# Kernel tuning notes

Hardware: AMD Instinct MI355X
Metric: run time of the kernel (lower is better)

## Reference

```python
"""Hybrid bidirectional encoder layer (parallel head groups, Hymba-style) applied to two request groups with shared weights.

Inputs:
  x_prompt (BATCH, SEQ, D_MODEL), x_sample (DEC_BATCH, DEC_SEQ, D_MODEL)
  c_prompt (BATCH, D_MODEL), c_sample (DEC_BATCH, D_MODEL)  per-sequence conditioning vectors
  weights stacked over DEPTH layers.
Outputs: (y_prompt (BATCH, SEQ, D_MODEL), y_sample (DEC_BATCH, DEC_SEQ, D_MODEL)).

Per layer: adaLN(c) -> shift/scale/gate; h = RMSNorm_pre(x)*(1+scale)+shift; one combined input
projection split into [pool | q | k | v | gate]; branch A = multi-scale centred mean pooling minus token,
per-group linear, per-channel scale; branch B = bidirectional retention (forward + backward chunkwise
scans with separate learned multi-scale decays, rotary q/k, per-head group norm); concat * SiLU(gate);
one output projection; RMSNorm_post; x + gate * post.
"""
import jax, jax.numpy as jnp
from jax import lax
import numpy as np

D_MODEL = 1024
BATCH = 8
SEQ = 8192
DEPTH = 1
DEC_BATCH = 8
DEC_SEQ = 4096

D_MIX = 2 * D_MODEL
D_POOL = D_MIX // 2
D_RET = D_MIX - D_POOL
POOL_WINDOWS = (2, 4, 8, 16)
N_POOL_GROUPS = len(POOL_WINDOWS)
POOL_GROUP = D_POOL // N_POOL_GROUPS
N_RET_HEADS = 8
RET_HEAD_DIM = D_RET // N_RET_HEADS
CHUNK = 128
ROPE_BASE = 10000.0
NORM_EPS = 1e-6
D_IN = D_POOL + 3 * D_RET + D_MIX


def rms_norm(x, g):
    xf = x.astype(jnp.float32)
    y = xf * lax.rsqrt(jnp.mean(xf * xf, axis=-1, keepdims=True) + NORM_EPS)
    return (y * g.astype(jnp.float32)).astype(x.dtype)


def multiscale_pool(u, w_grp, scale):
    """u: (B, S, D_POOL) -> (B, S, D_POOL) float32. Centred mean over [t-w/2, t+w/2) minus token."""
    B, S, _ = u.shape
    uf = u.astype(jnp.float32).reshape(B, S, N_POOL_GROUPS, POOL_GROUP)
    cs = jnp.concatenate([jnp.zeros((B, 1, N_POOL_GROUPS, POOL_GROUP), jnp.float32),
                          jnp.cumsum(uf, axis=1)], axis=1)
    t = np.arange(S)
    outs = []
    for g, w in enumerate(POOL_WINDOWS):
        lo = np.clip(t - w // 2, 0, S)
        hi = np.clip(t + w // 2, 0, S)
        csg = cs[:, :, g]
        win_sum = jnp.take(csg, hi, axis=1) - jnp.take(csg, lo, axis=1)
        mean = win_sum / jnp.asarray(hi - lo, jnp.float32)[None, :, None]
        outs.append(mean - uf[:, :, g])
    p = jnp.stack(outs, axis=2)
    p = jnp.einsum('bsgc,gcd->bsgd', p, w_grp.astype(jnp.float32)).reshape(B, S, D_POOL)
    return p * scale.astype(jnp.float32)


def rope(x, pos):
    """x: (B, H, S, d) float32, pos: (S,) float32."""
    half = x.shape[-1] // 2
    freqs = ROPE_BASE ** (-jnp.arange(half, dtype=jnp.float32) / half)
    ang = pos[:, None] * freqs[None, :]
    cos, sin = jnp.cos(ang), jnp.sin(ang)
    x1, x2 = x[..., :half], x[..., half:]
    return jnp.concatenate([x1 * cos - x2 * sin, x2 * cos + x1 * sin], axis=-1)


def log_decay(a):
    """gamma = 1 - 2^-a per head; returns log gamma (float32)."""
    return jnp.log1p(-jnp.exp2(-a.astype(jnp.float32)))


def chunk_retention(q, k, v, log_gamma, strict):
    """Chunkwise-recurrent retention o_t = sum_{s<=t (or s<t)} gamma^{t-s} (q_t.k_s) v_s.
    q, k, v: (B, H, S, d) float32; log_gamma: (H,)."""
    B, H, S, d = q.shape
    n = S // CHUNK
    to_chunks = lambda t: jnp.moveaxis(t.reshape(B, H, n, CHUNK, d), 2, 0)
    idx = jnp.arange(CHUNK, dtype=jnp.float32)
    diff = idx[:, None] - idx[None, :]
    mask = diff > 0 if strict else diff >= 0
    lg = log_gamma[:, None, None]
    D = jnp.where(mask[None], jnp.exp(jnp.where(mask, diff, 0.0)[None] * lg), 0.0)
    q_decay = jnp.exp((idx + 1.0)[None, :] * log_gamma[:, None])[..., None]
    k_decay = jnp.exp((CHUNK - 1.0 - idx)[None, :] * log_gamma[:, None])[..., None]
    chunk_decay = jnp.exp(CHUNK * log_gamma)[:, None, None]

    def step(state, inp):
        qc, kc, vc = inp
        inner = jnp.einsum('bhid,bhjd->bhij', qc, kc) * D
        o = (jnp.einsum('bhij,bhjv->bhiv', inner, vc)
             + jnp.einsum('bhid,bhdv->bhiv', qc * q_decay, state))
        state = state * chunk_decay + jnp.einsum('bhjd,bhjv->bhdv', kc * k_decay, vc)
        return state, o

    state0 = jnp.zeros((B, H, d, d), jnp.float32)
    _, o = lax.scan(step, state0, (to_chunks(q), to_chunks(k), to_chunks(v)))
    return jnp.moveaxis(o, 0, 2).reshape(B, H, S, d)


def bidir_retention(q, k, v, dec_f, dec_b):
    """q, k, v: (B, S, D_RET) -> (B, S, D_RET) float32."""
    B, S, _ = q.shape
    heads = lambda t: t.reshape(B, S, N_RET_HEADS, RET_HEAD_DIM).transpose(0, 2, 1, 3).astype(jnp.float32)
    pos = jnp.arange(S, dtype=jnp.float32)
    qh = rope(heads(q), pos)
    kh = rope(heads(k), pos) * (RET_HEAD_DIM ** -0.5)
    vh = heads(v)
    rev = lambda t: jnp.flip(t, axis=2)
    o_f = chunk_retention(qh, kh, vh, log_decay(dec_f), strict=False)
    o_b = rev(chunk_retention(rev(qh), rev(kh), rev(vh), log_decay(dec_b), strict=True))
    o = o_f + o_b
    mu = jnp.mean(o, axis=-1, keepdims=True)
    var = jnp.mean(jnp.square(o - mu), axis=-1, keepdims=True)
    o = (o - mu) * lax.rsqrt(var + NORM_EPS)
    return o.transpose(0, 2, 1, 3).reshape(B, S, D_RET)


def encoder_layer(x, c, ada_w, ada_b, g_pre, g_post, w_in, pool_w, pool_scale, dec_f, dec_b, w_out):
    mod = jnp.einsum('bd,de->be', jax.nn.silu(c), ada_w) + ada_b
    shift, scale, gate = jnp.split(mod, 3, axis=-1)
    h = rms_norm(x, g_pre) * (1.0 + scale[:, None, :]) + shift[:, None, :]
    proj = jnp.einsum('bsd,de->bse', h, w_in)
    u_pool, q, k, v, z = jnp.split(
        proj, [D_POOL, D_POOL + D_RET, D_POOL + 2 * D_RET, D_POOL + 3 * D_RET], axis=-1)
    y_pool = multiscale_pool(u_pool, pool_w, pool_scale)
    y_ret = bidir_retention(q, k, v, dec_f, dec_b)
    y = jnp.concatenate([y_pool, y_ret], axis=-1) * jax.nn.silu(z.astype(jnp.float32))
    out = jnp.einsum('bse,ed->bsd', y.astype(x.dtype), w_out)
    return x + gate[:, None, :] * rms_norm(out, g_post)


def setup_inputs(seed: int = 0) -> dict:
    key = jax.random.key(seed)
    ks = jax.random.split(key, 16)
    f32 = jnp.float32
    nrm = lambda k, shape, s: jax.random.normal(k, shape, f32) * s
    base_decay = 5.0 + jnp.arange(N_RET_HEADS, dtype=f32)
    return {
        "x_prompt": nrm(ks[0], (BATCH, SEQ, D_MODEL), 1.0),
        "x_sample": nrm(ks[1], (DEC_BATCH, DEC_SEQ, D_MODEL), 1.0),
        "c_prompt": nrm(ks[2], (BATCH, D_MODEL), 1.0),
        "c_sample": nrm(ks[3], (DEC_BATCH, D_MODEL), 1.0),
        "ada_w": nrm(ks[4], (DEPTH, D_MODEL, 3 * D_MODEL), D_MODEL ** -0.5),
        "ada_b": nrm(ks[5], (DEPTH, 3 * D_MODEL), 0.02),
        "norm_pre": 1.0 + nrm(ks[6], (DEPTH, D_MODEL), 0.02),
        "norm_post": 1.0 + nrm(ks[7], (DEPTH, D_MODEL), 0.02),
        "w_in": nrm(ks[8], (DEPTH, D_MODEL, D_IN), D_MODEL ** -0.5),
        "pool_w": nrm(ks[9], (DEPTH, N_POOL_GROUPS, POOL_GROUP, POOL_GROUP), POOL_GROUP ** -0.5),
        "pool_scale": 1.0 + nrm(ks[10], (DEPTH, D_POOL), 0.02),
        "ret_decay_fwd": base_decay[None, :] + nrm(ks[11], (DEPTH, N_RET_HEADS), 0.1),
        "ret_decay_bwd": base_decay[None, :] + nrm(ks[12], (DEPTH, N_RET_HEADS), 0.1),
        "w_out": nrm(ks[13], (DEPTH, D_MIX, D_MODEL), D_MIX ** -0.5),
    }


def reference(x_prompt, x_sample, c_prompt, c_sample, ada_w, ada_b, norm_pre, norm_post,
              w_in, pool_w, pool_scale, ret_decay_fwd, ret_decay_bwd, w_out):
    y_prompt = x_prompt
    y_sample = x_sample
    for l in range(DEPTH):
        params = (ada_w[l], ada_b[l], norm_pre[l], norm_post[l], w_in[l], pool_w[l],
                  pool_scale[l], ret_decay_fwd[l], ret_decay_bwd[l], w_out[l])
        y_prompt = encoder_layer(y_prompt, c_prompt, *params)
        y_sample = encoder_layer(y_sample, c_sample, *params)
    return (y_prompt, y_sample)
```

## Files before the change

### kernel.hip

```cpp
#include <hip/hip_runtime.h>
#include <hip/hip_cooperative_groups.h>
#include <cstdio>
#include <cstdint>
namespace cg = cooperative_groups;

#define LAS __attribute__((address_space(3)))
typedef unsigned short bf16_t;
typedef short bf16x8 __attribute__((ext_vector_type(8)));
typedef float f32x4 __attribute__((ext_vector_type(4)));
typedef unsigned u32x4 __attribute__((ext_vector_type(4)));
typedef unsigned u32x2 __attribute__((ext_vector_type(2)));

constexpr int NTHR = 512, NWAVES = 8;
constexpr int DM = 1024, DIN = 6144, DMIX = 2048;
constexpr int T_P = 65536, T_S = 32768, T_ALL = 98304, S_P = 8192, S_S = 4096;
constexpr float EPS = 1e-6f;
constexpr size_t MiB = 1u << 20;
constexpr size_t WS_MOD = 0;
constexpr size_t WS_WIN = 1 * MiB;
constexpr size_t WS_WOUT = 13 * MiB;
constexpr size_t WS_PART = 17 * MiB;
constexpr size_t WS_H = 24 * MiB;
constexpr size_t WS_U = 216 * MiB;
constexpr size_t WS_Q = 408 * MiB;
// ... 74 lines not shown
        const bool has_next = S.next(ui + 1, nxt);
        const char* nA = has_next ? nxt.a : cA; const char* nB = has_next ? nxt.b : cB;
        for (int t = 0; t < nt; t += 2) {
            const bool last = (t == nt - 2);
            const char* a1 = cA + (size_t)(t + 1) * kstep;
            const char* a2 = last ? nA : cA + (size_t)(t + 2) * kstep; const char* b2 = last ? nB : cB + (size_t)(t + 2) * kstep;
            const char* a3 = a2 + kstep; const char* b3 = b2 + kstep;
            PG8_LDB(B0, 0, 0); PG8_LDB(B1, 0, 1); PG8_SCHED; PG8_LDA(At, 0, 0); PG8_STAGE(PG8_SA(1, 1), a1 + hstep, voffA);
            PG8_WAIT_V(8); PG8_WAIT_L(0); PG8_BAR; PG8_MMA(0, 0, At, B0); PG8_MMA(0, 1, At, B1); PG8_BAR; PG8_SCHED;
            PG8_LDA(At, 0, 1); PG8_STAGE(PG8_SB(0, 0), b2, voffB); PG8_STAGE(PG8_SB(0, 1), b2 + hstep, voffB); PG8_STAGE(PG8_SA(0, 0), a2, voffA);
            PG8_WAIT_V(8); PG8_WAIT_L(0); PG8_BAR; PG8_MMA(1, 0, At, B0); PG8_MMA(1, 1, At, B1); PG8_BAR; PG8_SCHED;
            PG8_LDB(B0, 1, 0); PG8_LDB(B1, 1, 1); PG8_SCHED; PG8_LDA(At, 1, 0); PG8_STAGE(PG8_SA(0, 1), a2 + hstep, voffA);
            PG8_WAIT_V(8); PG8_WAIT_L(0); PG8_BAR; PG8_MMA(0, 0, At, B0); PG8_MMA(0, 1, At, B1); PG8_BAR; PG8_SCHED;
            PG8_LDA(At, 1, 1); PG8_STAGE(PG8_SB(1, 0), b3, voffB); PG8_STAGE(PG8_SB(1, 1), b3 + hstep, voffB); PG8_STAGE(PG8_SA(1, 0), a3, voffA);
            PG8_WAIT_V(8); PG8_WAIT_L(0); PG8_BAR; PG8_MMA(1, 0, At, B0); PG8_MMA(1, 1, At, B1); PG8_BAR; PG8_SCHED;
        }
        if (wr == 0) PG8_BAR;
        E(acc, cur, wr, wc, fr, fq);
        if (!has_next) break;
#pragma unroll
        for (int a = 0; a < 2; ++a)
#pragma unroll
            for (int b = 0; b < 2; ++b)
#pragma unroll
                for (int m = 0; m < 4; ++m)
#pragma unroll
                    for (int n = 0; n < 2; ++n) acc[a][b][m][n] = (f32x4){0.f, 0.f, 0.f, 0.f};
        cur = nxt; cA = nA; cB = nB; ++ui;
        if (wr == 1) PG8_BAR;
    }
    PG8_WAIT_V(0);
    PG8_BAR;
#undef PG8_SA
#undef PG8_SB
#undef PG8_STAGE
#undef PG8_LDA
#undef PG8_LDB
#undef PG8_MMA
#undef PG8_WAIT_V
#undef PG8_WAIT_L
#undef PG8_BAR
#undef PG8_SCHED
}
}

struct Args { const float* in[14]; float* out; unsigned char* ws; int ph_lo, ph_hi; };

struct Ctx {
    const float *xp, *xs, *cp, *cs, *ada_w, *ada_b, *g_pre, *g_post, *w_in, *pool_w, *pool_scale, *dec_f, *dec_b, *w_out;
    float* out; unsigned char* ws;
    float* mod; bf16_t *WinT, *WoutT; float* part; bf16_t *H, *U, *Q, *Kb, *VT, *Z, *KV, *OUTB;
    int tid, lane, wave, G, bid;
};
__device__ __forceinline__ const float* x_row(const Ctx& F, int m) { return m < T_P ? F.xp + (size_t)m * DM : F.xs + (size_t)(m - T_P) * DM; }

__device__ __forceinline__ int colmap(int rho) {
    const int pn = rho >> 8;
    if (pn < 4 || pn >= 12) return rho;
    const int s = rho & 255, bj = s >> 7, sp = s & 127;
    return 1024 * (pn >> 2) + (2 * (pn & 3) + (sp >> 6)) * 128 + 64 * bj + (sp & 63);
}
__device__ __forceinline__ void p0_write_tile(bf16_t* WT, int Kdst, int row0, int k0, LAS float* scr, int lane) {
    asm volatile("s_waitcnt lgkmcnt(0)" ::: "memory");
    const int c = lane & 7;
#pragma unroll
    for (int j = 0; j < 4; ++j) { const int n = (lane >> 3) + 8 * j; const LAS float* s = scr + (8 * c) * 33 + n;
        u32x4 o; o.x = pk_bf16(s[0 * 33], s[1 * 33]); o.y = pk_bf16(s[2 * 33], s[3 * 33]); o.z = pk_bf16(s[4 * 33], s[5 * 33]); o.w = pk_bf16(s[6 * 33], s[7 * 33]);
        *(u32x4*)(WT + (size_t)(row0 + n) * Kdst + k0 + 8 * c) = o; }
    asm volatile("s_waitcnt lgkmcnt(0)" ::: "memory");
}
__device__ __forceinline__ void p0_transpose_item(const float* W, int N, int k0, int n0src, bf16_t* WT, int Kdst, int row0, LAS float* scr, int lane) {
#pragma unroll 8
    for (int i = 0; i < 32; ++i) { const int kk = 2 * i + (lane >> 5); scr[kk * 33 + (lane & 31)] = W[(size_t)(k0 + kk) * N + n0src + (lane & 31)]; }
    p0_write_tile(WT, Kdst, row0, k0, scr, lane);
}
__device__ __forceinline__ void p0_fold_item(const Ctx& F, int item, LAS float* scr, int lane) {
    const int kb = item >> 5, nb = item & 31, k0 = 64 * kb, rho0 = 32 * nb, g = rho0 >> 8, d0 = rho0 & 255;
    const int kl = lane >> 3, dg = lane & 7;
    f32x4 acc[8];
#pragma unroll
    for (int q = 0; q < 8; ++q) acc[q] = (f32x4){0.f, 0.f, 0.f, 0.f};
    const float* pw0 = F.pool_w + (size_t)g * 65536 + d0 + 4 * dg;
    const float* wi0 = F.w_in + (size_t)(k0 + kl) * DIN + g * 256;
    for (int c = 0; c < 256; c += 4) {
        f32x4 pw[4];
#pragma unroll
        for (int cc = 0; cc < 4; ++cc) pw[cc] = *(const f32x4*)(pw0 + (size_t)(c + cc) * 256);
#pragma unroll
        for (int q = 0; q < 8; ++q) { const f32x4 wv = *(const f32x4*)(wi0 + (size_t)(8 * q) * DIN + c);
            acc[q] += wv.x * pw[0] + wv.y * pw[1] + wv.z * pw[2] + wv.w * pw[3]; }
    }
#pragma unroll
    for (int q = 0; q < 8; ++q)
#pragma unroll
        for (int e = 0; e < 4; ++e) scr[(kl + 8 * q) * 33 + 4 * dg + e] = acc[q][e];
    p0_write_tile(F.WinT, DM, rho0, k0, scr, lane);
}
__device__ __forceinline__ void p0_prologue(const Ctx& F, LAS unsigned char* lds) {
    LAS float* scr = (LAS float*)(lds + F.wave * 16384);
    if (F.bid < 48) {
        LAS float* sv = scr; LAS float* red = (LAS float*)(lds + F.wave * 16384 + 12288);
        const int kw0 = 128 * F.wave;
        for (int idx = F.lane; idx < 2048; idx += 64) { const int r = idx >> 7, kk = idx & 127;
            const float c = r < 8 ? F.cp[r * DM + kw0 + kk] : F.cs[(r - 8) * DM + kw0 + kk]; sv[idx] = silu_f(c); }
        asm volatile("s_waitcnt lgkmcnt(0)" ::: "memory");
        float a16[16];
#pragma unroll
        for (int r = 0; r < 16; ++r) a16[r] = 0.f;
        const float* wp = F.ada_w + (size_t)kw0 * 3072 + 64 * F.bid + F.lane;
        for (int kk = 0; kk < 128; ++kk) { const float wv = wp[(size_t)kk * 3072];
#pragma unroll
            for (int r = 0; r < 16; ++r) a16[r] += sv[r * 128 + kk] * wv; }
#pragma unroll
        for (int r = 0; r < 16; ++r) red[r * 64 + F.lane] = a16[r];
        __syncthreads();
        for (int o = F.tid; o < 1024; o += NTHR) { const int r = o >> 6, col = o & 63; float s = F.ada_b[64 * F.bid + col];
#pragma unroll
            for (int w = 0; w < 8; ++w) s += *((LAS float*)(lds + w * 16384 + 12288) + r * 64 + col);
            F.mod[r * 3072 + 64 * F.bid + col] = s; }
    }
    const int gw = F.bid * NWAVES + F.wave, NGW = F.G * NWAVES;
    constexpr int I_FOLD = 512, I_IN = 16 * 160, I_OUT = 32 * 32;
    for (int it = gw; it < I_FOLD + I_IN + I_OUT; it += NGW) {
        int r = it;
        if (r < I_FOLD) { p0_fold_item(F, r, scr, F.lane); continue; } r -= I_FOLD;
        if (r < I_IN) { const int kb = r / 160, nb = r % 160, rho0 = 1024 + 32 * nb; p0_transpose_item(F.w_in, DIN, 64 * kb, colmap(rho0), F.WinT, DM, rho0, scr, F.lane); continue; } r -= I_IN;
        { const int kb = r >> 5, nb = r & 31; p0_transpose_item(F.w_out, DM, 64 * kb, 32 * nb, F.WoutT, DMIX, 32 * nb, scr, F.lane); }
    }
}

__device__ __forceinline__ void p1_prenorm(const Ctx& F) {
    const int gw = F.bid * NWAVES + F.wave, NGW = F.G * NWAVES;
    for (int gi = gw; gi < T_ALL / 16; gi += NGW) {
        const int m0 = gi * 16; int b16, pos; row_info(m0, b16, pos);
        const float* md = F.mod + b16 * 3072;
        f32x4 ga[4], sh[4];
#pragma unroll
        for (int j = 0; j < 4; ++j) { const int c = 4 * F.lane + 256 * j; const f32x4 g = *(const f32x4*)(F.g_pre + c), sc = *(const f32x4*)(md + 1024 + c);
            ga[j] = g * (sc + 1.0f); sh[j] = *(const f32x4*)(md + c); }
        for (int r = 0; r < 16; ++r) {
            const f32x4* xr = (const f32x4*)x_row(F, m0 + r) + F.lane;
            f32x4 v[4]; float s = 0.f;
#pragma unroll
            for (int j = 0; j < 4; ++j) { v[j] = xr[64 * j]; s += (v[j].x * v[j].x + v[j].y * v[j].y) + (v[j].z * v[j].z + v[j].w * v[j].w); }
            const float rstd = rsqrtf(wave_sum(s) * (1.f / DM) + EPS);
            u32x2* o8 = (u32x2*)(F.H + (size_t)(m0 + r) * DM) + F.lane;
#pragma unroll
            for (int j = 0; j < 4; ++j) { const f32x4 y = v[j] * rstd * ga[j] + sh[j]; u32x2 w; w.x = pk_bf16(y.x, y.y); w.y = pk_bf16(y.z, y.w); o8[64 * j] = w; }
        }
    }
}

struct SchedIn {
    const char* H; const char* W; int G, c;
    __device__ __forceinline__ bool next(int i, pg8::Unit& u) const {
        int pm, pn; if (!pg8::order_next(i, G, c, T_ALL / 256, DIN / 256, pm, pn)) return false;
        const size_t tstep = (size_t)256 * DM * 2; const char* hp = H + (size_t)pm * tstep; const char* wp = W + (size_t)pn * tstep;
        const bool sw = (pn >= 12 && pn < 16);
        u.a = sw ? wp : hp; u.b = sw ? hp : wp; u.pm = pm; u.pn = pn; return true;
    }
};
struct EpiIn {
    bf16_t *U, *Q, *Kb, *VT, *Z;
    __device__ __forceinline__ void operator()(const f32x4 (&acc)[2][2][4][2], const pg8::Unit& u, int wr, int wc, int fr, int fq) const {
        const int pm = u.pm, pn = u.pn;
        if (pn < 4) {
#pragma unroll
            for (int ai = 0; ai < 2; ++ai)
#pragma unroll
                for (int m = 0; m < 4; ++m) { bf16_t* rp = U + (size_t)(pm * 256 + ai * 128 + wr * 64 + m * 16 + fr) * DM + pn * 256 + wc * 32 + 8 * fq;
#pragma unroll
                    for (int bj = 0; bj < 2; ++bj) { const f32x4 v0 = acc[ai][bj][m][0], v1 = acc[ai][bj][m][1];
                        u32x4 w; w.x = pk_bf16(v0[0], v0[1]); w.y = pk_bf16(v0[2], v0[3]); w.z = pk_bf16(v1[0], v1[1]); w.w = pk_bf16(v1[2], v1[3]);
                        *(u32x4*)(rp + bj * 128) = w; } }
        } else if (pn < 12) {
            const bool isk = pn >= 8; bf16_t* base = isk ? Kb : Q; const float scl = isk ? 0.08838834764831845f : 1.0f;
            const int head = 2 * (pn & 3) + (wc >> 1), dlo = 32 * (wc & 1) + 8 * fq;
            const int pos0 = pm < 256 ? (pm & 31) * 256 : ((pm - 256) & 15) * 256;
            float cf[8];
#pragma unroll
            for (int e = 0; e < 8; ++e) cf[e] = __builtin_amdgcn_exp2f(-(float)(dlo + e) * 0.20762050593046014f) * 0.15915494309189535f;
#pragma unroll
            for (int ai = 0; ai < 2; ++ai)
#pragma unroll
                for (int m = 0; m < 4; ++m) {
                    const int rl = ai * 128 + wr * 64 + m * 16 + fr; const float fpos = (float)(pos0 + rl);
                    float o1[8], o2[8];
#pragma unroll
                    for (int e = 0; e < 8; ++e) {
                        const float rev = fpos * cf[e]; const float fr_ = __builtin_amdgcn_fractf(rev);
                        const float sn = __builtin_amdgcn_sinf(fr_), cs = __builtin_amdgcn_cosf(fr_);
                        const float x1 = acc[ai][0][m][e >> 2][e & 3], x2 = acc[ai][1][m][e >> 2][e & 3];
// ... 6 lines not shown
                }
        } else if (pn < 16) {
            int b, t0, S; size_t gbase;
            if (pm < 256) { b = pm >> 5; t0 = (pm & 31) * 256; S = S_P; gbase = 0; } else { const int q = pm - 256; b = q >> 4; t0 = (q & 15) * 256; S = S_S; gbase = (size_t)64 * 128 * S_P; }
#pragma unroll
            for (int ai = 0; ai < 2; ++ai)
#pragma unroll
                for (int m = 0; m < 4; ++m) { const int head = 2 * (pn - 12) + ai, dv = wr * 64 + m * 16 + fr;
                    bf16_t* rp = VT + gbase + ((size_t)(b * 8 + head) * 128 + dv) * S + t0 + wc * 32 + 8 * fq;
#pragma unroll
                    for (int bj = 0; bj < 2; ++bj) { const f32x4 v0 = acc[ai][bj][m][0], v1 = acc[ai][bj][m][1];
                        u32x4 w; w.x = pk_bf16(v0[0], v0[1]); w.y = pk_bf16(v0[2], v0[3]); w.z = pk_bf16(v1[0], v1[1]); w.w = pk_bf16(v1[2], v1[3]);
                        *(u32x4*)(rp + bj * 128) = w; } }
        } else {
#pragma unroll
            for (int ai = 0; ai < 2; ++ai)
#pragma unroll
                for (int m = 0; m < 4; ++m) { bf16_t* rp = Z + (size_t)(pm * 256 + ai * 128 + wr * 64 + m * 16 + fr) * DMIX + (pn - 16) * 256 + wc * 32 + 8 * fq;
#pragma unroll
                    for (int bj = 0; bj < 2; ++bj) { const f32x4 v0 = acc[ai][bj][m][0], v1 = acc[ai][bj][m][1];
                        u32x4 w; w.x = pk_bf16(silu_f(v0[0]), silu_f(v0[1])); w.y = pk_bf16(silu_f(v0[2]), silu_f(v0[3])); w.z = pk_bf16(silu_f(v1[0]), silu_f(v1[1])); w.w = pk_bf16(silu_f(v1[2]), silu_f(v1[3]));
                        *(u32x4*)(rp + bj * 128) = w; } }
        }
    }
};

struct RItem { int S, m0, h, nsc, sc; const bf16_t* vt; };
__device__ __forceinline__ RItem ritem(const Ctx& F, int it) {
    RItem r;
    if (it < 2048) { const int bh = it >> 5; r.sc = it & 31; r.S = S_P; r.nsc = 32; r.h = bh & 7; r.m0 = (bh >> 3) * S_P + r.sc * 256; r.vt = F.VT + (size_t)bh * 128 * S_P + r.sc * 256; }
    else { const int q = it - 2048, bh = q >> 4; r.sc = q & 15; r.S = S_S; r.nsc = 16; r.h = bh & 7; r.m0 = T_P + (bh >> 3) * S_S + r.sc * 256; r.vt = F.VT + (size_t)64 * 128 * S_P + (size_t)bh * 128 * S_S + r.sc * 256; }
    return r;
}
__device__ __forceinline__ float log2_gamma(const float* dec, int h) { return log1pf(-exp2f(-dec[h])) * 1.4426950408889634f; }

__device__ __forceinline__ void ra_item(const Ctx& F, int it, LAS unsigned char* lds) {
    const RItem R = ritem(F, it);
    const int tid = F.tid, w = F.wave, lane = F.lane, l15 = lane & 15, g = lane >> 4;
    LAS unsigned char* Kl = lds;
    LAS unsigned char* Vl = lds + 69632;
#pragma unroll
    for (int p = 0; p < 8; ++p) { const int idx = p * NTHR + tid, row = idx >> 4, c = idx & 15;
        const u32x4 v = *(const u32x4*)(F.Kb + (size_t)(R.m0 + row) * DM + R.h * 128 + c * 8);
        LAS u32x2* d = (LAS u32x2*)(Kl + row * 264 + c * 16); d[0] = (u32x2){v.x, v.y}; d[1] = (u32x2){v.z, v.w}; }
#pragma unroll
    for (int p = 0; p < 8; ++p) { const int idx = p * NTHR + tid, row = idx >> 5, c = idx & 31;
        const u32x4 v = *(const u32x4*)(R.vt + (size_t)row * R.S + c * 8);
        *(LAS u32x4*)(Vl + row * 528 + c * 16) = v; }
    __syncthreads();
    const int dir = w >> 2, dk0 = (w & 3) * 32;
    const float lg2 = log2_gamma(dir ? F.dec_b : F.dec_f, R.h);
    f32x4 acc[2][8];
#pragma unroll
    for (int mt = 0; mt < 2; ++mt)
#pragma unroll
        for (int nt = 0; nt < 8; ++nt) acc[mt][nt] = (f32x4){0.f, 0.f, 0.f, 0.f};
    const LAS bf16_t* Ks = (const LAS bf16_t*)Kl;
#pragma unroll 2
    for (int kk = 0; kk < 8; ++kk) {
        float wj[8];
#pragma unroll
        for (int e = 0; e < 8; ++e) { const int j = 32 * kk + 8 * g + e; wj[e] = __builtin_amdgcn_exp2f(lg2 * (float)(dir ? j : 255 - j)); }
        bf16x8 af[2];
#pragma unroll
        for (int mt = 0; mt < 2; ++mt) { const int dk = dk0 + 16 * mt + l15; float t[8];
#pragma unroll
            for (int e = 0; e < 8; ++e) t[e] = __uint_as_float((unsigned)Ks[(32 * kk + 8 * g + e) * 132 + dk] << 16) * wj[e];
            u32x4 pa; pa.x = pk_bf16(t[0], t[1]); pa.y = pk_bf16(t[2], t[3]); pa.z = pk_bf16(t[4], t[5]); pa.w = pk_bf16(t[6], t[7]);
            af[mt] = __builtin_bit_cast(bf16x8, pa); }
#pragma unroll
        for (int nt = 0; nt < 8; ++nt) { const bf16x8 bfr = *(const LAS bf16x8*)(Vl + (16 * nt + l15) * 528 + (32 * kk + 8 * g) * 2);
#pragma unroll
            for (int mt = 0; mt < 2; ++mt) acc[mt][nt] = __builtin_amdgcn_mfma_f32_16x16x32_bf16(af[mt], bfr, acc[mt][nt], 0, 0, 0); }
    }
    bf16_t* kv = F.KV + (size_t)it * 32768 + dir * 16384;
#pragma unroll
    for (int mt = 0; mt < 2; ++mt)
#pragma unroll
        for (int nt = 0; nt < 8; ++nt) { const f32x4 v = acc[mt][nt]; u32x2 o; o.x = pk_bf16(v[0], v[1]); o.y = pk_bf16(v[2], v[3]);
            *(u32x2*)(kv + (16 * nt + l15) * 128 + dk0 + 16 * mt + 4 * g) = o; }
    __syncthreads();
}

__device__ __forceinline__ void pool_item(const Ctx& F, int pt) {
    const int cg8 = F.tid & 127, tq = F.tid >> 7, ch = 8 * cg8, half = 1 << (cg8 >> 5);
    const int m0 = pt * 64 + tq * 16; int b16, pos0; row_info(m0, b16, pos0);
    const int S = m0 < T_P ? S_P : S_S; const int mseq = m0 - pos0;
    const bf16_t* ub = F.U + (size_t)mseq * DM + ch;
    float ps[8];
    { const f32x4 a = *(const f32x4*)(F.pool_scale + ch), b = *(const f32x4*)(F.pool_scale + ch + 4); ps[0] = a.x; ps[1] = a.y; ps[2] = a.z; ps[3] = a.w; ps[4] = b.x; ps[5] = b.y; ps[6] = b.z; ps[7] = b.w; }
    float sum[8];
#pragma unroll
    for (int e = 0; e < 8; ++e) sum[e] = 0.f;
    { const int lo = max(pos0 - half, 0), hi = min(pos0 + half, S);
      for (int s = lo; s < hi; ++s) { const u32x4 v = *(const u32x4*)(ub + (size_t)s * DM);
          sum[0] += bf_lo(v.x); sum[1] += bf_hi(v.x); sum[2] += bf_lo(v.y); sum[3] += bf_hi(v.y); sum[4] += bf_lo(v.z); sum[5] += bf_hi(v.z); sum[6] += bf_lo(v.w); sum[7] += bf_hi(v.w); } }
    for (int r = 0; r < 16; ++r) {
        const int pos = pos0 + r;
        if (r > 0) {
            const int add = pos + half - 1, rem = pos - 1 - half;
            if (add < S) { const u32x4 v = *(const u32x4*)(ub + (size_t)add * DM);
                sum[0] += bf_lo(v.x); sum[1] += bf_hi(v.x); sum[2] += bf_lo(v.y); sum[3] += bf_hi(v.y); sum[4] += bf_lo(v.z); sum[5] += bf_hi(v.z); sum[6] += bf_lo(v.w); sum[7] += bf_hi(v.w); }
            if (rem >= 0) { const u32x4 v = *(const u32x4*)(ub + (size_t)rem * DM);
                sum[0] -= bf_lo(v.x); sum[1] -= bf_hi(v.x); sum[2] -= bf_lo(v.y); sum[3] -= bf_hi(v.y); sum[4] -= bf_lo(v.z); sum[5] -= bf_hi(v.z); sum[6] -= bf_lo(v.w); sum[7] -= bf_hi(v.w); }
        }
        const int lo = max(pos - half, 0), hi = min(pos + half, S); const float inv = 1.0f / (float)(hi - lo);
        const u32x4 c = *(const u32x4*)(ub + (size_t)pos * DM);
        bf16_t* zp = F.Z + (size_t)(mseq + pos) * DMIX + ch;
        const u32x4 z = *(const u32x4*)zp;
        float y[8];
        y[0] = (sum[0] * inv - bf_lo(c.x)) * ps[0] * bf_lo(z.x); y[1] = (sum[1] * inv - bf_hi(c.x)) * ps[1] * bf_hi(z.x);
        y[2] = (sum[2] * inv - bf_lo(c.y)) * ps[2] * bf_lo(z.y); y[3] = (sum[3] * inv - bf_hi(c.y)) * ps[3] * bf_hi(z.y);
        y[4] = (sum[4] * inv - bf_lo(c.z)) * ps[4] * bf_lo(z.z); y[5] = (sum[5] * inv - bf_hi(c.z)) * ps[5] * bf_hi(z.z);
        y[6] = (sum[6] * inv - bf_lo(c.w)) * ps[6] * bf_lo(z.w); y[7] = (sum[7] * inv - bf_hi(c.w)) * ps[7] * bf_hi(z.w);
        u32x4 o; o.x = pk_bf16(y[0], y[1]); o.y = pk_bf16(y[2], y[3]); o.z = pk_bf16(y[4], y[5]); o.w = pk_bf16(y[6], y[7]);
        *(u32x4*)zp = o;
    }
}

__device__ __forceinline__ void rb_scan(const Ctx& F) {
    for (int q = F.bid; q < 1024; q += F.G) {
        const int seq = q >> 3, dir = (q >> 2) & 1, quarter = q & 3;
        const int nsc = seq < 64 ? 32 : 16, it0 = seq < 64 ? seq * 32 : 2048 + (seq - 64) * 16, h = seq & 7;
        const float Gd = __builtin_amdgcn_exp2f(256.0f * log2_gamma(dir ? F.dec_b : F.dec_f, h));
        bf16_t* base = F.KV + (size_t)it0 * 32768 + dir * 16384 + quarter * 4096 + F.tid * 8;
        float st[8];
#pragma unroll
        for (int e = 0; e < 8; ++e) st[e] = 0.f;
        for (int s0 = 0; s0 < nsc; s0 += 4) {
            u32x4 v[4];
#pragma unroll
            for (int u = 0; u < 4; ++u) { const int sc = dir ? nsc - 1 - (s0 + u) : s0 + u; v[u] = *(const u32x4*)(base + (size_t)sc * 32768); }
#pragma unroll
            for (int u = 0; u < 4; ++u) { const int sc = dir ? nsc - 1 - (s0 + u) : s0 + u;
                u32x4 o; o.x = pk_bf16(st[0], st[1]); o.y = pk_bf16(st[2], st[3]); o.z = pk_bf16(st[4], st[5]); o.w = pk_bf16(st[6], st[7]);
                *(u32x4*)(base + (size_t)sc * 32768) = o;
                st[0] = st[0] * Gd + bf_lo(v[u].x); st[1] = st[1] * Gd + bf_hi(v[u].x); st[2] = st[2] * Gd + bf_lo(v[u].y); st[3] = st[3] * Gd + bf_hi(v[u].y);
                st[4] = st[4] * Gd + bf_lo(v[u].z); st[5] = st[5] * Gd + bf_hi(v[u].z); st[6] = st[6] * Gd + bf_lo(v[u].w); st[7] = st[7] * Gd + bf_hi(v[u].w); }
        }
    }
}

__device__ __forceinline__ unsigned rc_voff(int lane, int v, unsigned pitch) { const int rsub = lane >> 4, cpos = lane & 15; return (unsigned)rsub * pitch + (unsigned)((cpos ^ (4 * v + rsub)) << 4); }
__device__ __forceinline__ void rc_issue_A(const Ctx& F, const RItem& R, int h2, LAS unsigned char* buf, int w, int lane) {
    const bool isk = w < 4; const unsigned pitch = isk ? 2048u : 2u * (unsigned)R.S;
    const char* ub = isk ? (const char*)(F.Kb + (size_t)(R.m0 + 128 * h2) * DM + R.h * 128) : (const char*)(R.vt + 128 * h2);
    LAS unsigned char* lb = buf + (isk ? 0 : 32768) + (w & 3) * 8192;
    unsigned vo[4];
#pragma unroll
    for (int v = 0; v < 4; ++v) vo[v] = rc_voff(lane, v, pitch);
#pragma unroll
    for (int i = 0; i < 8; ++i) {
        const int qq = 8 * (w & 3) + i;
        __builtin_amdgcn_global_load_lds((const unsigned*)(ub + (size_t)(4 * qq) * pitch + vo[i & 3]), (LAS unsigned*)(lb + i * 1024), 16, 0, 0);
    }
}
__device__ __forceinline__ void rc_issue_B(const Ctx& F, int it, LAS unsigned char* buf, int w, int lane) {
    const char* ub = (const char*)(F.KV + (size_t)it * 32768) + w * 8192;
    LAS unsigned char* lb = buf + w * 8192;
    unsigned vo[4];
#pragma unroll
    for (int v = 0; v < 4; ++v) vo[v] = rc_voff(lane, v, 256u);
#pragma unroll
    for (int i = 0; i < 8; ++i)
        __builtin_amdgcn_global_load_lds((const unsigned*)(ub + i * 1024 + vo[i & 3]), (LAS unsigned*)(lb + i * 1024), 16, 0, 0);
}
__device__ __forceinline__ void rc_load_q(const Ctx& F, const RItem& R, int w, int l15, int g, bf16x8 (&qf)[2][4]) {
#pragma unroll
    for (int n2 = 0; n2 < 2; ++n2)
#pragma unroll
        for (int kk = 0; kk < 4; ++kk) qf[n2][kk] = *(const bf16x8*)(F.Q + (size_t)(R.m0 + 32 * w + 16 * n2 + l15) * DM + R.h * 128 + 32 * kk + 8 * g);
}
__device__ __forceinline__ void rc_half(const LAS unsigned char* buf, const LAS float* tab, int h2, const bf16x8 (&qf)[2][4], f32x4 (&o)[8][2],
                                        const float (&fa)[2], const float (&ba)[2], const int (&irow)[2], int l15, int g) {
#pragma unroll 1
    for (int k2 = 0; k2 < 4; ++k2) {
        f32x4 s[2][2];
#pragma unroll
        for (int jj = 0; jj < 2; ++jj)
#pragma unroll
            for (int n2 = 0; n2 < 2; ++n2) s[jj][n2] = (f32x4){0.f, 0.f, 0.f, 0.f};
#pragma unroll
        for (int jj = 0; jj < 2; ++jj)
#pragma unroll
            for (int kk = 0; kk < 4; ++kk) { const bf16x8 a = *(const LAS bf16x8*)(buf + (16 * (2 * k2 + jj) + l15) * 256 + (((4 * kk + g) ^ l15) << 4));
#pragma unroll
                for (int n2 = 0; n2 < 2; ++n2) s[jj][n2] = __builtin_amdgcn_mfma_f32_16x16x32_bf16(a, qf[n2][kk], s[jj][n2], 0, 0, 0); }
        const int jb = 128 * h2 + 32 * k2 + 4 * g;
        f32x4 tf[2], tb[2];
#pragma unroll
        for (int jj = 0; jj < 2; ++jj) { tf[jj] = *(const LAS f32x4*)(tab + jb + 16 * jj); tb[jj] = *(const LAS f32x4*)(tab + 256 + jb + 16 * jj); }
        bf16x8 pf[2];
#pragma unroll
        for (int n2 = 0; n2 < 2; ++n2) { float p[8];
#pragma unroll
            for (int jj = 0; jj < 2; ++jj)
#pragma unroll
                for (int r = 0; r < 4; ++r) { const int j = jb + 16 * jj + r; const float d = (j <= irow[n2]) ? fa[n2] * tf[jj][r] : ba[n2] * tb[jj][r]; p[4 * jj + r] = s[jj][n2][r] * d; }
            u32x4 pp; pp.x = pk_bf16(p[0], p[1]); pp.y = pk_bf16(p[2], p[3]); pp.z = pk_bf16(p[4], p[5]); pp.w = pk_bf16(p[6], p[7]);
            pf[n2] = __builtin_bit_cast(bf16x8, pp); }
// ... 74 lines not shown
            for (int mt = 0; mt < 8; ++mt) { const f32x4 d = o[mt][n2] - mu; s2 += (d[0] * d[0] + d[1] * d[1]) + (d[2] * d[2] + d[3] * d[3]); }
            s2 += __shfl_xor(s2, 16); s2 += __shfl_xor(s2, 32);
            const float rs = rsqrtf(s2 * (1.0f / 128.0f) + EPS);
            bf16_t* zp = zbase + (size_t)(16 * n2) * DMIX;
#pragma unroll
            for (int mt = 0; mt < 8; ++mt) { const u32x2 z = *(const u32x2*)(zp + 16 * mt); const f32x4 d = (o[mt][n2] - mu) * rs;
                u32x2 ov; ov.x = pk_bf16(d[0] * bf_lo(z.x), d[1] * bf_hi(z.x)); ov.y = pk_bf16(d[2] * bf_lo(z.y), d[3] * bf_hi(z.y));
                *(u32x2*)(zp + 16 * mt) = ov; }
        }
    }
    RC_WAIT_BAR();
}

struct SchedOut {
    const char* Y; const char* W; int G, c;
    __device__ __forceinline__ bool next(int i, pg8::Unit& u) const {
        int pm, pn; if (!pg8::order_next(i, G, c, T_ALL / 256, DM / 256, pm, pn)) return false;
        const size_t tstep = (size_t)256 * DMIX * 2; u.a = Y + (size_t)pm * tstep; u.b = W + (size_t)pn * tstep; u.pm = pm; u.pn = pn; return true;
    }
};
struct EpiOut {
    bf16_t* O; float* part;
    __device__ __forceinline__ void operator()(const f32x4 (&acc)[2][2][4][2], const pg8::Unit& u, int wr, int wc, int fr, int fq) const {
#pragma unroll
        for (int ai = 0; ai < 2; ++ai)
#pragma unroll
            for (int m = 0; m < 4; ++m) { const size_t row = (size_t)(u.pm * 256 + ai * 128 + wr * 64 + m * 16 + fr); bf16_t* rp = O + row * DM + u.pn * 256 + wc * 32 + 8 * fq; float ss = 0.f;
#pragma unroll
                for (int bj = 0; bj < 2; ++bj) { const f32x4 v0 = acc[ai][bj][m][0], v1 = acc[ai][bj][m][1];
                    ss += (v0[0] * v0[0] + v0[1] * v0[1]) + (v0[2] * v0[2] + v0[3] * v0[3]) + (v1[0] * v1[0] + v1[1] * v1[1]) + (v1[2] * v1[2] + v1[3] * v1[3]);
                    u32x4 w; w.x = pk_bf16(v0[0], v0[1]); w.y = pk_bf16(v0[2], v0[3]); w.z = pk_bf16(v1[0], v1[1]); w.w = pk_bf16(v1[2], v1[3]);
                    *(u32x4*)(rp + bj * 128) = w; }
                ss += __shfl_xor(ss, 16); ss += __shfl_xor(ss, 32);
                if (fq == 0) part[row * 16 + u.pn * 4 + wc] = ss; }
    }
};

__device__ __forceinline__ void p7_final(const Ctx& F) {
    const int gw = F.bid * NWAVES + F.wave, NGW = F.G * NWAVES;
    for (int gi = gw; gi < T_ALL / 16; gi += NGW) {
        const int m0 = gi * 16; int b16, pos; row_info(m0, b16, pos);
        const float* md = F.mod + b16 * 3072 + 2048;
        f32x4 gg[4];
#pragma unroll
        for (int j = 0; j < 4; ++j) { const int c = 4 * F.lane + 256 * j; gg[j] = *(const f32x4*)(F.g_post + c) * *(const f32x4*)(md + c); }
        for (int r = 0; r < 16; ++r) {
            const int m = m0 + r;
            float ss = F.part[(size_t)m * 16 + (F.lane & 15)];
            ss += __shfl_xor(ss, 1); ss += __shfl_xor(ss, 2); ss += __shfl_xor(ss, 4); ss += __shfl_xor(ss, 8);
            const float rstd = rsqrtf(ss * (1.f / DM) + EPS);
            const f32x4* xr = (const f32x4*)x_row(F, m) + F.lane;
            const u32x2* orow = (const u32x2*)(F.OUTB + (size_t)m * DM) + F.lane;
            f32x4* dst = (f32x4*)(F.out + (size_t)m * DM) + F.lane;
#pragma unroll
            for (int j = 0; j < 4; ++j) { const u32x2 ov = orow[64 * j]; const f32x4 xv = xr[64 * j];
                f32x4 y; y.x = xv.x + gg[j].x * (bf_lo(ov.x) * rstd); y.y = xv.y + gg[j].y * (bf_hi(ov.x) * rstd); y.z = xv.z + gg[j].z * (bf_lo(ov.y) * rstd); y.w = xv.w + gg[j].w * (bf_hi(ov.y) * rstd);
                dst[64 * j] = y; }
        }
    }
}

#ifndef PROBE_DUP
#define PROBE_DUP 0
#endif
__global__ void __launch_bounds__(NTHR, 2) fwd_megakernel(Args args) {
    extern __shared__ __attribute__((aligned(16))) unsigned char smem[];
    cg::grid_group grid = cg::this_grid();
    LAS unsigned char* lds = (LAS unsigned char*)smem;
    Ctx F;
    F.xp = args.in[0]; F.xs = args.in[1]; F.cp = args.in[2]; F.cs = args.in[3]; F.ada_w = args.in[4]; F.ada_b = args.in[5]; F.g_pre = args.in[6]; F.g_post = args.in[7];
    F.w_in = args.in[8]; F.pool_w = args.in[9]; F.pool_scale = args.in[10]; F.dec_f = args.in[11]; F.dec_b = args.in[12]; F.w_out = args.in[13];
    F.out = args.out; F.ws = args.ws;
    F.mod = (float*)(args.ws + WS_MOD); F.WinT = (bf16_t*)(args.ws + WS_WIN); F.WoutT = (bf16_t*)(args.ws + WS_WOUT); F.part = (float*)(args.ws + WS_PART);
    F.H = (bf16_t*)(args.ws + WS_H); F.U = (bf16_t*)(args.ws + WS_U); F.Q = (bf16_t*)(args.ws + WS_Q); F.Kb = (bf16_t*)(args.ws + WS_K); F.VT = (bf16_t*)(args.ws + WS_VT);
    F.Z = (bf16_t*)args.out; F.KV = (bf16_t*)(args.ws + WS_H); F.OUTB = (bf16_t*)(args.ws + WS_U);
    F.tid = threadIdx.x; F.lane = F.tid & 63; F.wave = __builtin_amdgcn_readfirstlane(F.tid >> 6); F.G = gridDim.x; F.bid = blockIdx.x;
    const int lo = args.ph_lo, hi = args.ph_hi;
#define IN(k) (lo <= (k) && (k) < hi)
#define SEAM(k) do { if (IN(k) && IN((k) + 1)) grid.sync(); } while (0)
    if (IN(0)) { p0_prologue(F, lds); if (PROBE_DUP == 10) { __syncthreads(); p0_prologue(F, lds); } } SEAM(0);
    if (IN(1)) { p1_prenorm(F); if (PROBE_DUP == 11) p1_prenorm(F); } SEAM(1);
    if (IN(2)) { for (int rep = 0; rep < (PROBE_DUP == 2 ? 2 : 1); ++rep) { SchedIn S{(const char*)F.H, (const char*)F.WinT, F.G, F.bid}; EpiIn E{F.U, F.Q, F.Kb, F.VT, F.Z}; pg8::gemm_phase<EpiIn, SchedIn>(lds, DM, S, E); } } SEAM(2);
    if (IN(3)) {
        if (F.bid & 1) for (int pt = F.bid; pt < T_ALL / 64; pt += F.G) pool_item(F, pt);
        for (int rep = 0; rep < (PROBE_DUP == 3 ? 2 : 1); ++rep) for (int it = F.bid; it < 3072; it += F.G) ra_item(F, it, lds);
        if (!(F.bid & 1)) for (int pt = F.bid; pt < T_ALL / 64; pt += F.G) pool_item(F, pt);
    } SEAM(3);
    if (IN(4)) { rb_scan(F); } SEAM(4);
    if (IN(5)) { rc_phase(F, lds); } SEAM(5);
    if (IN(6)) { for (int rep = 0; rep < (PROBE_DUP == 6 ? 2 : 1); ++rep) { SchedOut S{(const char*)F.Z, (const char*)F.WoutT, F.G, F.bid}; EpiOut E{F.OUTB, F.part}; pg8::gemm_phase<EpiOut, SchedOut>(lds, DMIX, S, E); } } SEAM(6);
    if (IN(7)) { p7_final(F); if (PROBE_DUP == 17) p7_final(F); }
}

#ifndef N_LAUNCH_MODE
#define N_LAUNCH_MODE 1
#endif

extern "C" void kernel_launch(void* const* d_in, const int* in_sizes, int n_in, void* d_out, int out_size, void* d_ws, size_t ws_size, hipStream_t stream) {
    static int grid = 0;
    if (grid == 0) {
        if (n_in != 14 || out_size != T_ALL * DM || ws_size < WS_END) { fprintf(stderr, "kernel_launch: unexpected shapes (n_in %d out %d ws %zu)\n", n_in, out_size, ws_size); grid = -1; return; }
        int dev = 0, cus = 0, per_cu = 0;
        hipGetDevice(&dev); hipDeviceGetAttribute(&cus, hipDeviceAttributeMultiprocessorCount, dev);
        if (hipFuncSetAttribute((const void*)fwd_megakernel, hipFuncAttributeMaxDynamicSharedMemorySize, LDS_BYTES) != hipSuccess) { fprintf(stderr, "kernel_launch: hipFuncSetAttribute failed\n"); grid = -1; return; }
        if (hipOccupancyMaxActiveBlocksPerMultiprocessor(&per_cu, (const void*)fwd_megakernel, NTHR, LDS_BYTES) != hipSuccess || per_cu < 1) { fprintf(stderr, "kernel_launch: occupancy query says %d\n", per_cu); per_cu = 1; }
        (void)hipGetLastError();
        grid = cus * per_cu;
        fprintf(stderr, "kernel_launch: cus %d per_cu %d grid %d\n", cus, per_cu, grid);
    }
    if (grid < 0) return;
    Args a{};
    for (int i = 0; i < 14; ++i) a.in[i] = (const float*)d_in[i];
    a.out = (float*)d_out; a.ws = (unsigned char*)d_ws;
#if N_LAUNCH_MODE == 1
    a.ph_lo = 0; a.ph_hi = 8;
    void* kargs[] = {&a};
    hipError_t e = hipLaunchCooperativeKernel((const void*)fwd_megakernel, dim3(grid), dim3(NTHR), kargs, LDS_BYTES, stream);
    if (e != hipSuccess) fprintf(stderr, "kernel_launch: cooperative launch failed: %s (grid %d)\n", hipGetErrorString(e), grid);
#else
    for (int p = 0; p < 8; ++p) { a.ph_lo = p; a.ph_hi = p + 1; hipLaunchKernelGGL(fwd_megakernel, dim3(grid), dim3(NTHR), LDS_BYTES, stream, a); }
#endif
}
```

Baseline: 2.751 ms.

## Stage pooling windows in LDS and shrink pool tiles to 32 rows

The multi-scale pooling item now loads a 48-row halo tile of U into shared memory once per block and computes sliding-window sums from LDS, instead of each thread rereading up to 2*half+ rows from global memory. Tiles shrink to 32 rows (8 per thread group), the gate values are prefetched into registers, and the odd/even interleaving of pooling and retention work is dropped so pooling always runs after ra_item. Small unroll pragmas are also added to the prologue fold and adaLN loops. This adds LDS use and two block barriers per pool item, and loses the previous overlap of pooling with retention across blocks.

New measurement: 2.600 ms. -5.5%, faster.

```diff
diff --git a/kernel.hip b/kernel.hip
--- a/kernel.hip
+++ b/kernel.hip
@@ -180,6 +180,7 @@
     for (int q = 0; q < 8; ++q) acc[q] = (f32x4){0.f, 0.f, 0.f, 0.f};
     const float* pw0 = F.pool_w + (size_t)g * 65536 + d0 + 4 * dg;
     const float* wi0 = F.w_in + (size_t)(k0 + kl) * DIN + g * 256;
+#pragma unroll 4
     for (int c = 0; c < 256; c += 4) {
         f32x4 pw[4];
 #pragma unroll
@@ -206,6 +207,7 @@
 #pragma unroll
         for (int r = 0; r < 16; ++r) a16[r] = 0.f;
         const float* wp = F.ada_w + (size_t)kw0 * 3072 + 64 * F.bid + F.lane;
+#pragma unroll 8
         for (int kk = 0; kk < 128; ++kk) { const float wv = wp[(size_t)kk * 3072];
 #pragma unroll
             for (int r = 0; r < 16; ++r) a16[r] += sv[r * 128 + kk] * wv; }
@@ -378,40 +380,48 @@
     __syncthreads();
 }
 
-__device__ __forceinline__ void pool_item(const Ctx& F, int pt) {
-    const int cg8 = F.tid & 127, tq = F.tid >> 7, ch = 8 * cg8, half = 1 << (cg8 >> 5);
-    const int m0 = pt * 64 + tq * 16; int b16, pos0; row_info(m0, b16, pos0);
+__device__ __forceinline__ void acc8(float (&s)[8], const u32x4 v, float sg) {
+    s[0] += sg * bf_lo(v.x); s[1] += sg * bf_hi(v.x); s[2] += sg * bf_lo(v.y); s[3] += sg * bf_hi(v.y); s[4] += sg * bf_lo(v.z); s[5] += sg * bf_hi(v.z); s[6] += sg * bf_lo(v.w); s[7] += sg * bf_hi(v.w);
+}
+__device__ __forceinline__ void pool_item(const Ctx& F, int pt, LAS unsigned char* lds) {
+    const int tid = F.tid, cg8 = tid & 127, tq = tid >> 7, ch = 8 * cg8, half = 1 << (cg8 >> 5);
+    const int m0 = pt * 32; int b16, pos0; row_info(m0, b16, pos0);
     const int S = m0 < T_P ? S_P : S_S; const int mseq = m0 - pos0;
-    const bf16_t* ub = F.U + (size_t)mseq * DM + ch;
+    const bf16_t* ub = F.U + (size_t)mseq * DM;
+    u32x4 stg[12];
+#pragma unroll
+    for (int p = 0; p < 12; ++p) { const int idx = p * NTHR + tid, row = idx >> 7, c = idx & 127, pos = pos0 - 8 + row;
+        stg[p] = (pos >= 0 && pos < S) ? *(const u32x4*)(ub + (size_t)pos * DM + c * 8) : (u32x4){0u, 0u, 0u, 0u}; }
+    bf16_t* zp = F.Z + (size_t)(m0 + 8 * tq) * DMIX + ch;
+    u32x4 zv[8];
+#pragma unroll
+    for (int r = 0; r < 8; ++r) zv[r] = *(const u32x4*)(zp + (size_t)r * DMIX);
+#pragma unroll
+    for (int p = 0; p < 12; ++p) { const int idx = p * NTHR + tid; *(LAS u32x4*)(lds + (idx >> 7) * 2048 + (idx & 127) * 16) = stg[p]; }
+    __syncthreads();
     float ps[8];
     { const f32x4 a = *(const f32x4*)(F.pool_scale + ch), b = *(const f32x4*)(F.pool_scale + ch + 4); ps[0] = a.x; ps[1] = a.y; ps[2] = a.z; ps[3] = a.w; ps[4] = b.x; ps[5] = b.y; ps[6] = b.z; ps[7] = b.w; }
+    const LAS unsigned char* col = lds + cg8 * 16;
+    const int t0 = 8 * tq;
     float sum[8];
 #pragma unroll
     for (int e = 0; e < 8; ++e) sum[e] = 0.f;
-    { const int lo = max(pos0 - half, 0), hi = min(pos0 + half, S);
-      for (int s = lo; s < hi; ++s) { const u32x4 v = *(const u32x4*)(ub + (size_t)s * DM);
-          sum[0] += bf_lo(v.x); sum[1] += bf_hi(v.x); sum[2] += bf_lo(v.y); sum[3] += bf_hi(v.y); sum[4] += bf_lo(v.z); sum[5] += bf_hi(v.z); sum[6] += bf_lo(v.w); sum[7] += bf_hi(v.w); } }
-    for (int r = 0; r < 16; ++r) {
-        const int pos = pos0 + r;
-        if (r > 0) {
-            const int add = pos + half - 1, rem = pos - 1 - half;
-            if (add < S) { const u32x4 v = *(const u32x4*)(ub + (size_t)add * DM);
-                sum[0] += bf_lo(v.x); sum[1] += bf_hi(v.x); sum[2] += bf_lo(v.y); sum[3] += bf_hi(v.y); sum[4] += bf_lo(v.z); sum[5] += bf_hi(v.z); sum[6] += bf_lo(v.w); sum[7] += bf_hi(v.w); }
-            if (rem >= 0) { const u32x4 v = *(const u32x4*)(ub + (size_t)rem * DM);
-                sum[0] -= bf_lo(v.x); sum[1] -= bf_hi(v.x); sum[2] -= bf_lo(v.y); sum[3] -= bf_hi(v.y); sum[4] -= bf_lo(v.z); sum[5] -= bf_hi(v.z); sum[6] -= bf_lo(v.w); sum[7] -= bf_hi(v.w); }
-        }
+    for (int s2 = 0; s2 < 2 * half; ++s2) acc8(sum, *(const LAS u32x4*)(col + (t0 + 8 - half + s2) * 2048), 1.0f);
+#pragma unroll
+    for (int r = 0; r < 8; ++r) {
+        const int t = t0 + r, pos = pos0 + t;
+        if (r > 0) { acc8(sum, *(const LAS u32x4*)(col + (t + 7 + half) * 2048), 1.0f); acc8(sum, *(const LAS u32x4*)(col + (t + 7 - half) * 2048), -1.0f); }
         const int lo = max(pos - half, 0), hi = min(pos + half, S); const float inv = 1.0f / (float)(hi - lo);
-        const u32x4 c = *(const u32x4*)(ub + (size_t)pos * DM);
-        bf16_t* zp = F.Z + (size_t)(mseq + pos) * DMIX + ch;
-        const u32x4 z = *(const u32x4*)zp;
+        const u32x4 c = *(const LAS u32x4*)(col + (t + 8) * 2048), z = zv[r];
         float y[8];
         y[0] = (sum[0] * inv - bf_lo(c.x)) * ps[0] * bf_lo(z.x); y[1] = (sum[1] * inv - bf_hi(c.x)) * ps[1] * bf_hi(z.x);
         y[2] = (sum[2] * inv - bf_lo(c.y)) * ps[2] * bf_lo(z.y); y[3] = (sum[3] * inv - bf_hi(c.y)) * ps[3] * bf_hi(z.y);
         y[4] = (sum[4] * inv - bf_lo(c.z)) * ps[4] * bf_lo(z.z); y[5] = (sum[5] * inv - bf_hi(c.z)) * ps[5] * bf_hi(z.z);
         y[6] = (sum[6] * inv - bf_lo(c.w)) * ps[6] * bf_lo(z.w); y[7] = (sum[7] * inv - bf_hi(c.w)) * ps[7] * bf_hi(z.w);
         u32x4 o; o.x = pk_bf16(y[0], y[1]); o.y = pk_bf16(y[2], y[3]); o.z = pk_bf16(y[4], y[5]); o.w = pk_bf16(y[6], y[7]);
-        *(u32x4*)zp = o;
-    }
+        *(u32x4*)(zp + (size_t)r * DMIX) = o;
+    }
+    __syncthreads();
 }
 
 __device__ __forceinline__ void rb_scan(const Ctx& F) {
@@ -652,9 +662,8 @@
     if (IN(1)) { p1_prenorm(F); if (PROBE_DUP == 11) p1_prenorm(F); } SEAM(1);
     if (IN(2)) { for (int rep = 0; rep < (PROBE_DUP == 2 ? 2 : 1); ++rep) { SchedIn S{(const char*)F.H, (const char*)F.WinT, F.G, F.bid}; EpiIn E{F.U, F.Q, F.Kb, F.VT, F.Z}; pg8::gemm_phase<EpiIn, SchedIn>(lds, DM, S, E); } } SEAM(2);
     if (IN(3)) {
-        if (F.bid & 1) for (int pt = F.bid; pt < T_ALL / 64; pt += F.G) pool_item(F, pt);
-        for (int rep = 0; rep < (PROBE_DUP == 3 ? 2 : 1); ++rep) for (int it = F.bid; it < 3072; it += F.G) ra_item(F, it, lds);
-        if (!(F.bid & 1)) for (int pt = F.bid; pt < T_ALL / 64; pt += F.G) pool_item(F, pt);
+        for (int it = F.bid; it < 3072; it += F.G) ra_item(F, it, lds);
+        for (int pt = F.bid; pt < T_ALL / 32; pt += F.G) pool_item(F, pt, lds);
     } SEAM(3);
     if (IN(4)) { rb_scan(F); } SEAM(4);
     if (IN(5)) { rc_phase(F, lds); } SEAM(5);
```
